# Kernel optimization log

Hardware: AMD Instinct MI355X
Metric: run time of the kernel (lower is better)

## Reference

```python
import math
import jax, jax.numpy as jnp
from jax import lax

D_MODEL = 1024
BATCH = 8
SEQ = 4096
DEPTH = 2

HEAD_DIM = 64
ROPE_THETA = 500000.0
ROPE_FRAC = 4
QBLK = 128
EPS = 1e-6

DIFF_HEADS = 4
DIFF_DC = HEAD_DIM // 2
DIFF_DV = HEAD_DIM
MLSTM_HEADS = 4
MLSTM_DQK = HEAD_DIM
MLSTM_DV = HEAD_DIM
MLSTM_CHUNK = 64
CONV_W = 4
SB_HEADS = 4
SB_D = HEAD_DIM
DSA_HEADS = 4
DSA_D = HEAD_DIM
IDX_HEADS = 8
IDX_D = 32
DSA_TOPK_MAX = 256
N_BRANCH = 4
BRANCH_W = 4 * HEAD_DIM
D_FF = 2816

IN_COLS = (
    ("diff_q", DIFF_HEADS * 2 * DIFF_DC),
    ("diff_k", DIFF_HEADS * 2 * DIFF_DC),
    ("diff_v", DIFF_HEADS * DIFF_DV),
    ("ml_qk", 2 * MLSTM_HEADS * MLSTM_DQK),
    ("ml_v", MLSTM_HEADS * MLSTM_DV),
    ("ml_i", MLSTM_HEADS),
    ("ml_f", MLSTM_HEADS),
    ("ml_o", MLSTM_HEADS * MLSTM_DV),
    ("sb_q", SB_HEADS * SB_D),
    ("sb_k", SB_HEADS * SB_D),
    ("sb_v", SB_HEADS * SB_D),
    ("dsa_q", DSA_HEADS * DSA_D),
    ("dsa_k", DSA_D),
    ("dsa_v", DSA_D),
    ("idx_q", IDX_HEADS * IDX_D),
    ("idx_k", IDX_D),
    ("idx_w", IDX_HEADS),
    ("gates", N_BRANCH * D_MODEL),
)
N_IN = sum(w for _, w in IN_COLS)


def rmsnorm(x, g):
    xf = x.astype(jnp.float32)
    y = xf * lax.rsqrt(jnp.mean(xf * xf, axis=-1, keepdims=True) + EPS)
    return (y * g.astype(jnp.float32)).astype(x.dtype)


def rope(x, pos, rot_dim):
    half = rot_dim // 2
    inv = ROPE_THETA ** (-jnp.arange(half, dtype=jnp.float32) / half)
    ang = pos.astype(jnp.float32)[..., None] * inv
    ang = ang.reshape(ang.shape[:2] + (1,) * (x.ndim - 3) + (half,))
    cos, sin = jnp.cos(ang).astype(x.dtype), jnp.sin(ang).astype(x.dtype)
    x1, x2, rest = x[..., :half], x[..., half:rot_dim], x[..., rot_dim:]
    return jnp.concatenate([x1 * cos - x2 * sin, x1 * sin + x2 * cos, rest], axis=-1)


def split_cols(z):
    out, off = {}, 0
    for name, w in IN_COLS:
        out[name] = z[..., off:off + w]
        off += w
    return out


def causal_mask(q0, q1, strict):
    qpos = jnp.arange(q0, q1)[:, None]
    kpos = jnp.arange(q1)[None, :]
    return (kpos < qpos) if strict else (kpos <= qpos)


def sweep(block_fn, seq):
    return jnp.concatenate([block_fn(q0, q0 + QBLK) for q0 in range(0, seq, QBLK)], axis=1)


def swiglu(h, w_gu, w_down):
    g, u = jnp.split(h @ w_gu, 2, axis=-1)
    return (jax.nn.silu(g) * u) @ w_down


def causal_conv(x, w, b):
    y = lax.conv_general_dilated(x, w[:, None, :].astype(x.dtype), window_strides=(1,),
                                 padding=[(CONV_W - 1, 0)],
                                 dimension_numbers=("NWC", "WIO", "NWC"),
                                 feature_group_count=x.shape[-1])
    return y + b


def diff_attention(c, pos, qk_g, lam_p, head_g, layer_idx):
    B, S, _ = c["diff_q"].shape
    q = c["diff_q"].reshape(B, S, DIFF_HEADS, 2, DIFF_DC)
    k = c["diff_k"].reshape(B, S, DIFF_HEADS, 2, DIFF_DC)
    v = c["diff_v"].reshape(B, S, DIFF_HEADS, DIFF_DV)
    q = rope(rmsnorm(q, qk_g[0]), pos, DIFF_DC // ROPE_FRAC)
    k = rope(rmsnorm(k, qk_g[1]), pos, DIFF_DC // ROPE_FRAC)
    lam_init = 0.8 - 0.6 * math.exp(-0.3 * layer_idx)
    lp = lam_p.astype(jnp.float32)
    lam = jnp.exp(jnp.sum(lp[0] * lp[1])) - jnp.exp(jnp.sum(lp[2] * lp[3])) + lam_init
    scale = DIFF_DC ** -0.5

    def block(q0, q1):
        s = jnp.einsum("bqhcd,bkhcd->bhcqk", q[:, q0:q1], k[:, :q1]).astype(jnp.float32) * scale
        p = jax.nn.softmax(jnp.where(causal_mask(q0, q1, False), s, -jnp.inf), axis=-1)
        a = p[:, :, 0] - lam * p[:, :, 1]
        return jnp.einsum("bhqk,bkhd->bqhd", a.astype(v.dtype), v[:, :q1])

    o = rmsnorm(sweep(block, S), head_g) * (1.0 - lam_init)
    return o.reshape(B, S, DIFF_HEADS * DIFF_DV)


def mlstm_chunkwise(q, k, v, ig, lf):
    B, S, H, DK = q.shape
    DV = v.shape[-1]
    L = MLSTM_CHUNK
    NC = S // L

    def chunks(a):
        a = a.reshape((B, NC, L, H) + a.shape[3:])
        return jnp.moveaxis(a, (1, 3), (0, 2))

    tri = jnp.tril(jnp.ones((L, L), dtype=bool))

    def step(carry, inp):
        C, n, m = carry
        qb, kb, vb, ib, fb = inp
        b = jnp.cumsum(fb, axis=-1)
        dl = jnp.where(tri, b[..., :, None] - b[..., None, :] + ib[..., None, :], -jnp.inf)
        inter = b + m[..., None]
        mt = jnp.maximum(inter, jnp.max(dl, axis=-1))
        dw = jnp.exp(dl - mt[..., None])
        iw = jnp.exp(inter - mt)
        s = jnp.einsum("bhtd,bhsd->bhts", qb, kb) * dw
        num = iw[..., None] * jnp.einsum("bhtd,bhde->bhte", qb, C) + jnp.einsum("bhts,bhse->bhte", s, vb)
        den = iw * jnp.einsum("bhtd,bhd->bht", qb, n) + jnp.sum(s, axis=-1)
        h = num / jnp.maximum(jnp.abs(den), jnp.exp(-mt))[..., None]
        bl = b[..., -1]
        g = bl[..., None] - b + ib
        m_new = jnp.maximum(bl + m, jnp.max(g, axis=-1))
        decay = jnp.exp(bl + m - m_new)
        wk = jnp.exp(g - m_new[..., None])
        C = decay[..., None, None] * C + jnp.einsum("bhs,bhsd,bhse->bhde", wk, kb, vb)
        n = decay[..., None] * n + jnp.einsum("bhs,bhsd->bhd", wk, kb)
        return (C, n, m_new), h

    f32 = jnp.float32
    init = (jnp.zeros((B, H, DK, DV), f32), jnp.zeros((B, H, DK), f32), jnp.zeros((B, H), f32))
    _, hs = lax.scan(step, init, (chunks(q.astype(f32)), chunks(k.astype(f32)), chunks(v.astype(f32)),
                                  chunks(ig), chunks(lf)))
    return jnp.moveaxis(hs, (0, 2), (1, 3)).reshape(B, S, H, DV)


def mlstm(c, conv_w, conv_b, gate_b, head_g):
    B, S, _ = c["ml_v"].shape
    qk = jax.nn.silu(causal_conv(c["ml_qk"], conv_w, conv_b))
    q, k = jnp.split(qk, 2, axis=-1)
    q = q.reshape(B, S, MLSTM_HEADS, MLSTM_DQK) * (MLSTM_DQK ** -0.5)
    k = k.reshape(B, S, MLSTM_HEADS, MLSTM_DQK)
    v = c["ml_v"].reshape(B, S, MLSTM_HEADS, MLSTM_DV)
    gb = gate_b.astype(jnp.float32)
    ig = c["ml_i"].astype(jnp.float32) + gb[0]
    lf = jax.nn.log_sigmoid(c["ml_f"].astype(jnp.float32) + gb[1])
    h = mlstm_chunkwise(q, k, v, ig, lf).astype(c["ml_v"].dtype)
    o = jax.nn.sigmoid(c["ml_o"]).reshape(B, S, MLSTM_HEADS, MLSTM_DV)
    return (o * rmsnorm(h, head_g)).reshape(B, S, MLSTM_HEADS * MLSTM_DV)


def stick_breaking(c):
    B, S, _ = c["sb_q"].shape
    q = c["sb_q"].reshape(B, S, SB_HEADS, SB_D)
    k = c["sb_k"].reshape(B, S, SB_HEADS, SB_D)
    v = c["sb_v"].reshape(B, S, SB_HEADS, SB_D)
    scale = SB_D ** -0.5

    def block(q0, q1):
        z = jnp.einsum("bqhd,bkhd->bhqk", q[:, q0:q1], k[:, :q1]).astype(jnp.float32) * scale
        mask = causal_mask(q0, q1, True)
        log_1m = jnp.where(mask, jax.nn.log_sigmoid(-z), 0.0)
        after = lax.cumsum(log_1m, axis=3, reverse=True) - log_1m
        a = jnp.where(mask, jnp.exp(jax.nn.log_sigmoid(z) + after), 0.0)
        return jnp.einsum("bhqk,bkhd->bqhd", a.astype(v.dtype), v[:, :q1])

    return sweep(block, S).reshape(B, S, SB_HEADS * SB_D)


def dsa(c, pos, qk_g):
    B, S, _ = c["dsa_q"].shape
    q = rope(rmsnorm(c["dsa_q"].reshape(B, S, DSA_HEADS, DSA_D), qk_g[0]), pos, DSA_D // ROPE_FRAC)
    k = rope(rmsnorm(c["dsa_k"], qk_g[1]), pos, DSA_D // ROPE_FRAC)
    v = c["dsa_v"]
    qi = rope(c["idx_q"].reshape(B, S, IDX_HEADS, IDX_D), pos, IDX_D // ROPE_FRAC)
    ki = rope(c["idx_k"], pos, IDX_D // ROPE_FRAC)
    wi = c["idx_w"]
    topk = min(DSA_TOPK_MAX, S // 4)
    scale = DSA_D ** -0.5
    gather = jax.vmap(lambda a, i: a[i])

    def block(q0, q1):
        qpos = jnp.arange(q0, q1)
        r = jax.nn.relu(jnp.einsum("bqhd,bkd->bqhk", qi[:, q0:q1], ki[:, :q1]).astype(jnp.float32))
        score = jnp.einsum("bqh,bqhk->bqk", wi[:, q0:q1].astype(jnp.float32), r)
        score = jnp.where(jnp.arange(q1)[None, None, :] <= qpos[None, :, None], score, -jnp.inf)
        _, sel = lax.top_k(score, min(topk, q1))
        valid = sel <= qpos[None, :, None]
        ks, vs = gather(k, sel), gather(v, sel)
        s = jnp.einsum("bqhd,bqnd->bhqn", q[:, q0:q1], ks).astype(jnp.float32) * scale
        p = jax.nn.softmax(jnp.where(valid[:, None], s, -jnp.inf), axis=-1)
        return jnp.einsum("bhqn,bqnd->bqhd", p.astype(v.dtype), vs)

    return sweep(block, S).reshape(B, S, DSA_HEADS * DSA_D)


def setup_inputs(seed: int = 0) -> dict:
    key = jax.random.key(seed)
    ks = jax.random.split(key, 24)
    nrm = lambda k, shape, s: jax.random.normal(k, shape, jnp.float32) * s
    gain = lambda k, shape: 1.0 + 0.01 * jax.random.normal(k, shape, jnp.float32)
    ml_w = 2 * MLSTM_HEADS * MLSTM_DQK
    i_bias = nrm(ks[10], (DEPTH, MLSTM_HEADS), 0.1)
    f_bias = jnp.linspace(3.0, 6.0, MLSTM_HEADS)[None, :] + nrm(ks[11], (DEPTH, MLSTM_HEADS), 0.1)
    positions = (jnp.arange(SEQ, dtype=jnp.int32)[None, :]
                 + jax.random.randint(ks[1], (BATCH, 1), 0, 1024, dtype=jnp.int32))
    return {
        "x": nrm(ks[0], (BATCH, SEQ, D_MODEL), 1.0),
        "positions": positions,
        "ffn1_norm": gain(ks[2], (DEPTH, D_MODEL)),
        "ffn1_w_gu": nrm(ks[3], (DEPTH, D_MODEL, 2 * D_FF), D_MODEL ** -0.5),
        "ffn1_w_down": nrm(ks[4], (DEPTH, D_FF, D_MODEL), D_FF ** -0.5),
        "mix_norm": gain(ks[5], (DEPTH, D_MODEL)),
        "w_in": nrm(ks[6], (DEPTH, D_MODEL, N_IN), D_MODEL ** -0.5),
        "diff_qk_norm": gain(ks[7], (DEPTH, 2, DIFF_DC)),
        "diff_lambda": nrm(ks[8], (DEPTH, 4, DIFF_DC), 0.1),
        "diff_head_norm": gain(ks[9], (DEPTH, DIFF_DV)),
        "ml_conv_w": nrm(ks[12], (DEPTH, CONV_W, ml_w), CONV_W ** -0.5),
        "ml_conv_b": nrm(ks[13], (DEPTH, ml_w), 0.01),
        "ml_gate_bias": jnp.stack([i_bias, f_bias], axis=1),
        "ml_head_norm": gain(ks[14], (DEPTH, MLSTM_DV)),
        "dsa_qk_norm": gain(ks[15], (DEPTH, 2, DSA_D)),
        "w_branch": nrm(ks[16], (DEPTH, N_BRANCH, BRANCH_W, D_MODEL), BRANCH_W ** -0.5),
        "w_out": nrm(ks[17], (DEPTH, D_MODEL, D_MODEL), D_MODEL ** -0.5),
        "ffn2_norm": gain(ks[18], (DEPTH, D_MODEL)),
        "ffn2_w_gu": nrm(ks[19], (DEPTH, D_MODEL, 2 * D_FF), D_MODEL ** -0.5),
        "ffn2_w_down": nrm(ks[20], (DEPTH, D_FF, D_MODEL), D_FF ** -0.5),
    }


def reference(x, positions, ffn1_norm, ffn1_w_gu, ffn1_w_down, mix_norm, w_in, diff_qk_norm,
              diff_lambda, diff_head_norm, ml_conv_w, ml_conv_b, ml_gate_bias, ml_head_norm,
              dsa_qk_norm, w_branch, w_out, ffn2_norm, ffn2_w_gu, ffn2_w_down):
    B, S, _ = x.shape
    for l in range(DEPTH):
        x = x + 0.5 * swiglu(rmsnorm(x, ffn1_norm[l]), ffn1_w_gu[l], ffn1_w_down[l])
        h = rmsnorm(x, mix_norm[l])
        c = split_cols(h @ w_in[l])
# ... rest of the reference not shown
```

## Files before the change

kernel.hip:

```cpp
#include <hip/hip_runtime.h>
#include <hip/hip_cooperative_groups.h>
#include <cstdio>
#include <cstdint>
namespace cg = cooperative_groups;
#ifndef PROBE_DUP
#define PROBE_DUP 0
#endif
namespace pg8 {
#define PG8_LAS __attribute__((address_space(3)))
typedef unsigned short bf16_t;
typedef short bf16x8 __attribute__((ext_vector_type(8)));
typedef float f32x4 __attribute__((ext_vector_type(4)));
typedef unsigned u32x4 __attribute__((ext_vector_type(4)));
constexpr int BM = 256, BK = 64, HALF = 128, HTB = HALF * BK * 2  , STAGE_BYTES = 8 * HTB, NXCD = 8, WGM = 8;

__host__ __device__ __forceinline__ int lds_byte(int r, int c) { const int st = (r >> 4) * 2 + (c >> 5), rr = r & 15, cc = c & 31, ob = rr * 64 + cc * 2; return st * 1024 + (ob ^ (((ob >> 9) & 1) << 5)); }
__host__ __device__ __forceinline__ void stage_rc(int b, int& R, int& C) { const int st = b / 1024, sb = b % 1024, swz = sb ^ (((sb >> 9) & 1) << 5); R = (st >> 1) * 16 + swz / 64; C = (st & 1) * 32 + (swz % 64) / 2; }
__host__ __device__ __forceinline__ int perm32(int rho) { const int n = rho >> 4, i = rho & 15; return 8 * (i >> 2) + 4 * n + (i & 3); }

struct Unit { int pm, pn; };
struct Gemm { const bf16_t* A; const bf16_t* Bt; int M, N, K; };

struct StaticOrder {
    int nM, nN, nwg, G, c;
// ... 852 lines not shown
            for (int i = 0; i < 8; ++i) dst[i * 72] = (bf16)f2bf(y[i] * wk);
            const u32x4 v = *(const u32x4*)(Z + ((size_t)b * SEQ + t) * ZP + 1280 + h * 64 + d0);
            LAS bf16* vd = VT + (cl * 64 + d0) * 72 + s;
            vd[0] = (bf16)(v.x & 0xffffu); vd[72] = (bf16)(v.x >> 16); vd[144] = (bf16)(v.y & 0xffffu); vd[216] = (bf16)(v.y >> 16);
            vd[288] = (bf16)(v.z & 0xffffu); vd[360] = (bf16)(v.z >> 16); vd[432] = (bf16)(v.w & 0xffffu); vd[504] = (bf16)(v.w >> 16);
        }
    }
    __syncthreads();
    const int cl = wv >> 1, dh = wv & 1, c = ci * 4 + cl;
    f32x16 acc[2];
#pragma unroll
    for (int eb = 0; eb < 2; ++eb)
#pragma unroll
        for (int r = 0; r < 16; ++r) acc[eb][r] = 0.f;
#pragma unroll
    for (int s4 = 0; s4 < 4; ++s4) {
        const s16x8 bk = *(const LAS s16x8*)(KT + (cl * 64 + dh * 32 + r32) * 72 + 16 * s4 + 8 * half);
#pragma unroll
        for (int eb = 0; eb < 2; ++eb) {
            const s16x8 av = *(const LAS s16x8*)(VT + (cl * 64 + eb * 32 + r32) * 72 + 16 * s4 + 8 * half);
            acc[eb] = __builtin_amdgcn_mfma_f32_32x32x16_bf16(av, bk, acc[eb], 0, 0, 0);
        }
    }
    float* ut = UT + ((size_t)(bh * 64 + c) * 64) * 64;
#pragma unroll
    for (int eb = 0; eb < 2; ++eb)
#pragma unroll
        for (int r = 0; r < 16; ++r) { const int e = eb * 32 + 8 * (r >> 2) + 4 * half + (r & 3); ut[e * 64 + dh * 32 + r32] = acc[eb][r]; }
    {
        const LAS bf16* kr = KT + (cl * 64 + dh * 32 + r32) * 72 + half * 32; float sm = 0.f;
#pragma unroll
        for (int i = 0; i < 4; ++i) { const u32x4 x = *(const LAS u32x4*)(kr + 8 * i); sm += (bflo(x.x) + bfhi(x.x)) + (bflo(x.y) + bfhi(x.y)) + (bflo(x.z) + bfhi(x.z)) + (bflo(x.w) + bfhi(x.w)); }
        sm += __shfl_xor(sm, 32);
        if (half == 0) UN[(bh * 64 + c) * 64 + dh * 32 + r32] = sm;
    }
}
__device__ __forceinline__ void mlS_item(const Params& p, int bh, int wv) {
    const int tid = tid_fresh(wv);
    const float* UT = (const float*)(p.ws + WS_UT) + (size_t)bh * 64 * 4096; const float* UN = (const float*)(p.ws + WS_UN) + bh * 4096;
    bf16* CT = (bf16*)(p.ws + WS_CT) + (size_t)bh * 64 * 4096; float* NV = (float*)(p.ws + WS_NV) + bh * 4096; const float* DEC = (const float*)(p.ws + WS_DEC) + bh * 64;
    f32x4 s0 = (f32x4){0.f, 0.f, 0.f, 0.f}, s1 = s0; float ns = 0.f;
#pragma unroll 4
    for (int c = 0; c < 64; ++c) {
        const float dec = DEC[c];
        const f32x4 u0 = *(const f32x4*)(UT + (size_t)c * 4096 + tid * 8), u1 = *(const f32x4*)(UT + (size_t)c * 4096 + tid * 8 + 4);
        u32x4 w; w.x = pk2(s0[0], s0[1]); w.y = pk2(s0[2], s0[3]); w.z = pk2(s1[0], s1[1]); w.w = pk2(s1[2], s1[3]);
        *(u32x4*)(CT + (size_t)c * 4096 + tid * 8) = w;
        s0 = s0 * dec + u0; s1 = s1 * dec + u1;
        if (tid < 64) { NV[c * 64 + tid] = ns; ns = ns * dec + UN[c * 64 + tid]; }
    }
}
__device__ __forceinline__ void mlD_item(const Params& p, int l, int bh, int ci, LAS unsigned char* lds, int wv) {
    const int tid = tid_fresh(wv), lane = tid & 63, half = lane >> 5, r32 = lane & 31, b = bh >> 2, h = bh & 3;
    const bf16* Z = (const bf16*)(p.ws + WS_BIG); const float* MLS = (const float*)(p.ws + WS_MLS); bf16* O1 = (bf16*)(p.ws + WS_O + OB_STRIDE);
    LAS bf16* Qs = (LAS bf16*)lds; LAS bf16* Ks = Qs + 4 * 64 * 72; LAS bf16* VT = Ks + 4 * 64 * 72;
    const float* cw = p.ml_conv_w + (size_t)l * 4 * 512; const float* cb = p.ml_conv_b + (size_t)l * 512;
    __syncthreads();
    {
        const int tt = tid >> 1, hr = tid & 1, cl = tt >> 6, s = tt & 63, t = (ci * 4) * 64 + tt;
#pragma unroll 1
        for (int q8 = 0; q8 < 4; ++q8) {
            const int d0 = hr * 32 + q8 * 8; float y[8];
            ml_conv8(Z, cw, cb, b, t, h * 64 + d0, y);
            u32x4 w; w.x = pk2(y[0] * 0.125f, y[1] * 0.125f); w.y = pk2(y[2] * 0.125f, y[3] * 0.125f); w.z = pk2(y[4] * 0.125f, y[5] * 0.125f); w.w = pk2(y[6] * 0.125f, y[7] * 0.125f);
            *(LAS u32x4*)(Qs + (cl * 64 + s) * 72 + d0) = w;
            ml_conv8(Z, cw, cb, b, t, 256 + h * 64 + d0, y);
            w.x = pk2(y[0], y[1]); w.y = pk2(y[2], y[3]); w.z = pk2(y[4], y[5]); w.w = pk2(y[6], y[7]);
            *(LAS u32x4*)(Ks + (cl * 64 + s) * 72 + d0) = w;
            const u32x4 v = *(const u32x4*)(Z + ((size_t)b * SEQ + t) * ZP + 1280 + h * 64 + d0);
            LAS bf16* vd = VT + (cl * 64 + d0) * 72 + s;
            vd[0] = (bf16)(v.x & 0xffffu); vd[72] = (bf16)(v.x >> 16); vd[144] = (bf16)(v.y & 0xffffu); vd[216] = (bf16)(v.y >> 16);
            vd[288] = (bf16)(v.z & 0xffffu); vd[360] = (bf16)(v.z >> 16); vd[432] = (bf16)(v.w & 0xffffu); vd[504] = (bf16)(v.w >> 16);
        }
    }
    __syncthreads();
    const int cl = wv >> 1, th = wv & 1, c = ci * 4 + cl, tloc = th * 32 + r32, tseq = c * 64 + tloc;
    const int ti = bh * 4096 + tseq;
    const float bs_t = MLS[ti], mt_t = MLS[2 * MLN + ti], iw_t = MLS[4 * MLN + ti];
    s16x8 qf[4];
#pragma unroll
    for (int s4 = 0; s4 < 4; ++s4) qf[s4] = *(const LAS s16x8*)(Qs + (cl * 64 + tloc) * 72 + 16 * s4 + 8 * half);
    f32x16 oacc[2];
#pragma unroll
    for (int eb = 0; eb < 2; ++eb)
#pragma unroll
        for (int r = 0; r < 16; ++r) oacc[eb][r] = 0.f;
    const bf16* CT = (const bf16*)(p.ws + WS_CT) + (size_t)(bh * 64 + c) * 4096;
#pragma unroll
    for (int s4 = 0; s4 < 4; ++s4)
#pragma unroll
        for (int eb = 0; eb < 2; ++eb) { const s16x8 ac = *(const s16x8*)(CT + (eb * 32 + r32) * 64 + 16 * s4 + 8 * half);
            oacc[eb] = __builtin_amdgcn_mfma_f32_32x32x16_bf16(ac, qf[s4], oacc[eb], 0, 0, 0); }
#pragma unroll
    for (int eb = 0; eb < 2; ++eb)
#pragma unroll
        for (int r = 0; r < 16; ++r) oacc[eb][r] *= iw_t;
    float qn = 0.f;
    { const float* nvp = (const float*)(p.ws + WS_NV) + (bh * 64 + c) * 64;
#pragma unroll
      for (int s4 = 0; s4 < 4; ++s4) { const f32x4 n0 = *(const f32x4*)(nvp + 16 * s4 + 8 * half), n1 = *(const f32x4*)(nvp + 16 * s4 + 8 * half + 4);
          const u32x4 qq = __builtin_bit_cast(u32x4, qf[s4]);
          qn += bflo(qq.x) * n0[0] + bfhi(qq.x) * n0[1] + bflo(qq.y) * n0[2] + bfhi(qq.y) * n0[3] + bflo(qq.z) * n1[0] + bfhi(qq.z) * n1[1] + bflo(qq.w) * n1[2] + bfhi(qq.w) * n1[3]; } }
    qn += __shfl_xor(qn, 32);
    float rs = 0.f;
#pragma unroll
    for (int sb = 0; sb < 2; ++sb) {
        if (sb <= th) {
            f32x16 sacc;
#pragma unroll
            for (int r = 0; r < 16; ++r) sacc[r] = 0.f;
#pragma unroll
            for (int s4 = 0; s4 < 4; ++s4) { const s16x8 ak = *(const LAS s16x8*)(Ks + (cl * 64 + sb * 32 + r32) * 72 + 16 * s4 + 8 * half);
                sacc = __builtin_amdgcn_mfma_f32_32x32x16_bf16(ak, qf[s4], sacc, 0, 0, 0); }
            const float* ap = MLS + MLN + bh * 4096 + c * 64 + sb * 32 + 4 * half;
#pragma unroll
            for (int g = 0; g < 4; ++g) { const f32x4 av = *(const f32x4*)(ap + 8 * g);
#pragma unroll
                for (int i = 0; i < 4; ++i) { const int s = sb * 32 + 8 * g + 4 * half + i; const float v = (s <= tloc) ? sacc[4 * g + i] * __expf(bs_t + av[i] - mt_t) : 0.f; sacc[4 * g + i] = v; rs += v; } }
#pragma unroll
            for (int s2 = 0; s2 < 2; ++s2) {
                u32x4 w; w.x = pkbf(sacc[8 * s2], sacc[8 * s2 + 1]); w.y = pkbf(sacc[8 * s2 + 2], sacc[8 * s2 + 3]); w.z = pkbf(sacc[8 * s2 + 4], sacc[8 * s2 + 5]); w.w = pkbf(sacc[8 * s2 + 6], sacc[8 * s2 + 7]);
                const s16x8 pf = __builtin_bit_cast(s16x8, w);
#pragma unroll
                for (int eb = 0; eb < 2; ++eb) {
                    const LAS bf16* vr = VT + (cl * 64 + eb * 32 + r32) * 72 + sb * 32 + 16 * s2 + 4 * half;
                    const u32x2 v0 = *(const LAS u32x2*)vr, v1 = *(const LAS u32x2*)(vr + 8);
                    const u32x4 vv = (u32x4){v0.x, v0.y, v1.x, v1.y};
                    oacc[eb] = __builtin_amdgcn_mfma_f32_32x32x16_bf16(__builtin_bit_cast(s16x8, vv), pf, oacc[eb], 0, 0, 0);
                }
            }
        }
    }
    rs += __shfl_xor(rs, 32);
    const float den = iw_t * qn + rs;
    const float dn = 1.f / fmaxf(fabsf(den), __expf(-mt_t));
    float ss = 0.f;
#pragma unroll
    for (int eb = 0; eb < 2; ++eb)
#pragma unroll
        for (int r = 0; r < 16; ++r) { const float v = oacc[eb][r] * dn; oacc[eb][r] = v; ss = fmaf(v, v, ss); }
    ss += __shfl_xor(ss, 32);
    const float rr = 1.f / sqrtf(ss * (1.f / 64.f) + EPS);
    const size_t tok = (size_t)b * SEQ + tseq;
    const float* hg = p.ml_head_norm + l * 64;
#pragma unroll
    for (int eb = 0; eb < 2; ++eb)
#pragma unroll
        for (int g = 0; g < 4; ++g) { const int e0 = eb * 32 + 8 * g + 4 * half; const f32x4 gg = *(const f32x4*)(hg + e0);
            const u32x2 og = *(const u32x2*)(Z + tok * ZP + 1536 + h * 64 + e0);
            u32x2 w; w.x = pkbf(sigmoidf_(bflo(og.x)) * oacc[eb][4 * g] * rr * gg[0], sigmoidf_(bfhi(og.x)) * oacc[eb][4 * g + 1] * rr * gg[1]);
            w.y = pkbf(sigmoidf_(bflo(og.y)) * oacc[eb][4 * g + 2] * rr * gg[2], sigmoidf_(bfhi(og.y)) * oacc[eb][4 * g + 3] * rr * gg[3]);
            *(u32x2*)(O1 + tok * 256 + h * 64 + e0) = w; }
}
__device__ __forceinline__ unsigned mono_bits(float s) { s = (s == 0.f) ? 0.f : s; const unsigned u = __float_as_uint(s); return (u & 0x80000000u) ? ~u : (u | 0x80000000u); }
__device__ __forceinline__ void dsa_item(const Params& p, int lds_l, int b, int qt, LAS unsigned char* lds, int wv) {
    const int tid = tid_fresh(wv), lane = tid & 63, w = wv, half = lane >> 5, r32 = lane & 31;
    const bf16* Z = (const bf16*)(p.ws + WS_BIG); const float* ZS = (const float*)(p.ws + WS_ZS); const bf16* IK = (const bf16*)(p.ws + WS_IK); bf16* O3 = (bf16*)(p.ws + WS_O + 3 * OB_STRIDE);
    LAS unsigned* hist = (LAS unsigned*)lds + w * 1024;
    LAS unsigned* maskw = (LAS unsigned*)(lds + 32768);
    LAS bf16* KC = (LAS bf16*)(lds + 49152);
    LAS bf16* Kd = (LAS bf16*)(lds + 81920); LAS bf16* VTd = Kd + 64 * 72;
    const size_t tokb = (size_t)b * SEQ; const int tb = qt * 32 + 4 * w;
    const int ntiles = qt + 1, nkeys = ntiles * 32, nchunks = (ntiles + 15) >> 4;
    s16x8 aq0, aq1;
    { const bf16* ap = Z + (tokb + tb + (r32 >> 3)) * ZP + 2816 + (r32 & 7) * 32 + half * 8; aq0 = *(const s16x8*)ap; aq1 = *(const s16x8*)(ap + 16); }
    float wq[4][4];
#pragma unroll
    for (int g = 0; g < 4; ++g) { const f32x4 x = *(const f32x4*)(ZS + (tokb + tb + g) * ZSP + 160 + 4 * half); wq[g][0] = x[0]; wq[g][1] = x[1]; wq[g][2] = x[2]; wq[g][3] = x[3]; }
    unsigned tau[4] = {0u, 0u, 0u, 0u}; int quota[4] = {1 << 30, 1 << 30, 1 << 30, 1 << 30};
    unsigned prefix[4] = {0u, 0u, 0u, 0u}; int krem[4] = {256, 256, 256, 256};
    int base[4] = {0, 0, 0, 0}, eqseen[4] = {0, 0, 0, 0};
    const unsigned lowmask = (1u << r32) - 1u;
#define DSA_SCORES(ktl, sc) do { const LAS bf16* kp_ = KC + ((ktl) * 32 + r32) * 32 + half * 8; \
        const s16x8 b0_ = *(const LAS s16x8*)kp_, b1_ = *(const LAS s16x8*)(kp_ + 16); f32x16 a_ = {0.f, 0.f, 0.f, 0.f, 0.f, 0.f, 0.f, 0.f, 0.f, 0.f, 0.f, 0.f, 0.f, 0.f, 0.f, 0.f}; \
        a_ = __builtin_amdgcn_mfma_f32_32x32x16_bf16(aq0, b0_, a_, 0, 0, 0); a_ = __builtin_amdgcn_mfma_f32_32x32x16_bf16(aq1, b1_, a_, 0, 0, 0); \
        _Pragma("unroll") for (int g_ = 0; g_ < 4; ++g_) { float pt_ = wq[g_][0] * fmaxf(a_[4 * g_], 0.f); pt_ = fmaf(wq[g_][1], fmaxf(a_[4 * g_ + 1], 0.f), pt_); \
            pt_ = fmaf(wq[g_][2], fmaxf(a_[4 * g_ + 2], 0.f), pt_); pt_ = fmaf(wq[g_][3], fmaxf(a_[4 * g_ + 3], 0.f), pt_); sc[g_] = pt_ + __shfl_xor(pt_, 32); } } while (0)
    const int pass0 = (qt >= 8) ? 0 : 4;
#pragma unroll 1
    for (int pass = pass0; pass < 5; ++pass) {
        const int shift = 24 - 8 * pass;
        if (pass < 4) {
#pragma unroll
            for (int i = 0; i < 4; ++i) *(LAS u32x4*)(hist + (i * 64 + lane) * 4) = (u32x4){0u, 0u, 0u, 0u};
        }
        const unsigned pfa = half ? prefix[2] : prefix[0], pfb = half ? prefix[3] : prefix[1];
        const int ta = tb + 2 * half, tbq = ta + 1;
        u32x4 pre[4];
#pragma unroll
        for (int i = 0; i < 4; ++i) { const int kb = (tid * 16 + i * 8192) >> 6; pre[i] = (kb < nkeys) ? *(const u32x4*)((const unsigned char*)(IK + tokb * 32) + tid * 16 + i * 8192) : (u32x4){0u, 0u, 0u, 0u}; }
#pragma unroll 1
        for (int ch = 0; ch < nchunks; ++ch) {
            __syncthreads();
#pragma unroll
            for (int i = 0; i < 4; ++i) *(LAS u32x4*)((LAS unsigned char*)KC + tid * 16 + i * 8192) = pre[i];
            __syncthreads();
            if (ch + 1 < nchunks) {
#pragma unroll
                for (int i = 0; i < 4; ++i) { const int kb = (ch + 1) * 512 + ((tid * 16 + i * 8192) >> 6);
                    pre[i] = (kb < nkeys) ? *(const u32x4*)((const unsigned char*)(IK + (tokb + (size_t)(ch + 1) * 512) * 32) + tid * 16 + i * 8192) : (u32x4){0u, 0u, 0u, 0u}; }
            }
            const int nt = min(16, ntiles - ch * 16);
            if (pass < 4) {
#pragma unroll 2
                for (int ktl = 0; ktl < nt; ++ktl) {
                    float sc[4]; DSA_SCORES(ktl, sc);
                    const int key = (ch * 16 + ktl) * 32 + r32;
                    const unsigned ma = mono_bits(half ? sc[2] : sc[0]), mb = mono_bits(half ? sc[3] : sc[1]);
                    const bool oka = (key <= ta) && (pass == 0 || (ma >> (shift + 8)) == pfa);
                    const bool okb = (key <= tbq) && (pass == 0 || (mb >> (shift + 8)) == pfb);
                    if (oka) __hip_atomic_fetch_add(hist + (2 * half) * 256 + ((ma >> shift) & 255u), 1u, __ATOMIC_RELAXED, __HIP_MEMORY_SCOPE_WORKGROUP);
                    if (okb) __hip_atomic_fetch_add(hist + (2 * half + 1) * 256 + ((mb >> shift) & 255u), 1u, __ATOMIC_RELAXED, __HIP_MEMORY_SCOPE_WORKGROUP);
                }
            } else {
#pragma unroll 1
                for (int ktl = 0; ktl < nt; ++ktl) {
                    float sc[4]; DSA_SCORES(ktl, sc);
                    const int key = (ch * 16 + ktl) * 32 + r32;
#pragma unroll
                    for (int g = 0; g < 4; ++g) {
                        const unsigned m = mono_bits(sc[g]); const bool valid = key <= tb + g;
                        const bool eq = valid && (m == tau[g]);
                        const unsigned beq = (unsigned)__ballot(eq);
                        const int rank = eqseen[g] + __popc(beq & lowmask);
                        const bool sel = valid && ((m > tau[g]) || (eq && rank < quota[g]));
                        const unsigned bsel = (unsigned)__ballot(sel);
                        if (lane == 0) maskw[(4 * w + g) * 128 + ch * 16 + ktl] = bsel;
                        base[g] += __popc(bsel); eqseen[g] += __popc(beq);
                    }
                }
            }
        }
        if (pass < 4) {
            LDS_WAIT();
#pragma unroll
            for (int g = 0; g < 4; ++g) {
                const u32x4 cv = *(const LAS u32x4*)(hist + g * 256 + lane * 4);
                const int c0 = (int)cv.x, c1 = (int)cv.y, c2 = (int)cv.z, c3 = (int)cv.w, tot = c0 + c1 + c2 + c3;
                int v = tot;
#pragma unroll
                for (int d = 1; d < 64; d <<= 1) { const int n = __shfl_down(v, d); if (lane + d < 64) v += n; }
                const int a3 = v - tot, a2 = a3 + c3, a1 = a2 + c2, a0 = a1 + c1; const int k = krem[g];
                int fb = -1, fa = 0;
                if (a3 < k && a3 + c3 >= k) { fb = 3; fa = a3; }
                else if (a2 < k && a2 + c2 >= k) { fb = 2; fa = a2; }
                else if (a1 < k && a1 + c1 >= k) { fb = 1; fa = a1; }
                else if (a0 < k && a0 + c0 >= k) { fb = 0; fa = a0; }
                const unsigned long long mk = __ballot(fb >= 0);
                const int src = (int)__builtin_ctzll(mk | (1ull << 63));
                const int bin = __shfl(4 * lane + fb, src), above = __shfl(fa, src);
                prefix[g] = (prefix[g] << 8) | (unsigned)bin; krem[g] = k - above;
            }
            if (pass == 3) {
#pragma unroll
                for (int g = 0; g < 4; ++g) { tau[g] = prefix[g]; quota[g] = krem[g]; }
            }
        }
    }
    (void)base;
    __syncthreads();
    {
        const float* sgn = p.dsa_qk_norm + lds_l * 128; float gqm = 0.f, gkm = 0.f;
#pragma unroll 2
        for (int i = 0; i < 64; ++i) { gqm = fmaxf(gqm, fabsf(sgn[i])); gkm = fmaxf(gkm, fabsf(sgn[64 + i])); }
        const float coff = 8.f * gqm * gkm;
        const int cb = w & 3, ksp = w >> 2, ql = 8 * cb + (r32 >> 2), hh = r32 & 3;
        s16x8 qf[4];
        { const bf16* qp = Z + (tokb + qt * 32 + ql) * ZP + 2560 + hh * 64 + 8 * half;
#pragma unroll
          for (int s4 = 0; s4 < 4; ++s4) qf[s4] = *(const s16x8*)(qp + 16 * s4); }
        f32x16 oacc[2];
#pragma unroll
        for (int db = 0; db < 2; ++db)
#pragma unroll
            for (int r = 0; r < 16; ++r) oacc[db][r] = 0.f;
        float lsum = 0.f;
        const int nT = (ntiles + 1) >> 1;
        const int skey = tid >> 3, sseg = tid & 7;
        const float* sgp = ZS + (tokb + skey) * ZSP + sseg * 16;
        f32x4 pr[4];
#pragma unroll
        for (int i = 0; i < 4; ++i) pr[i] = *(const f32x4*)(sgp + 4 * i);
#pragma unroll 1
        for (int tT = 0; tT < nT; ++tT) {
            __syncthreads();
            if (sseg < 4) {
                u32x4 w0, w1; w0.x = pkbf(pr[0][0], pr[0][1]); w0.y = pkbf(pr[0][2], pr[0][3]); w0.z = pkbf(pr[1][0], pr[1][1]); w0.w = pkbf(pr[1][2], pr[1][3]);
                w1.x = pkbf(pr[2][0], pr[2][1]); w1.y = pkbf(pr[2][2], pr[2][3]); w1.z = pkbf(pr[3][0], pr[3][1]); w1.w = pkbf(pr[3][2], pr[3][3]);
                *(LAS u32x4*)(Kd + skey * 72 + sseg * 16) = w0; *(LAS u32x4*)(Kd + skey * 72 + sseg * 16 + 8) = w1;
            } else {
                LAS bf16* vd = VTd + ((sseg - 4) * 16) * 72 + skey;
#pragma unroll
                for (int i = 0; i < 4; ++i) { const unsigned a0 = pkbf(pr[i][0], pr[i][1]), a1 = pkbf(pr[i][2], pr[i][3]);
                    vd[(4 * i) * 72] = (bf16)(a0 & 0xffffu); vd[(4 * i + 1) * 72] = (bf16)(a0 >> 16); vd[(4 * i + 2) * 72] = (bf16)(a1 & 0xffffu); vd[(4 * i + 3) * 72] = (bf16)(a1 >> 16); }
            }
            __syncthreads();
            if (tT + 1 < nT) {
#pragma unroll
                for (int i = 0; i < 4; ++i) pr[i] = *(const f32x4*)(sgp + (size_t)(tT + 1) * 64 * ZSP + 4 * i);
            }
            const int st = 2 * tT + ksp;
            if (st < ntiles) {
                const unsigned mw = maskw[ql * 128 + st];
                f32x16 sacc;
#pragma unroll
                for (int r = 0; r < 16; ++r) sacc[r] = 0.f;
#pragma unroll
                for (int s4 = 0; s4 < 4; ++s4) { const s16x8 ak = *(const LAS s16x8*)(Kd + (32 * ksp + r32) * 72 + 16 * s4 + 8 * half);
                    sacc = __builtin_amdgcn_mfma_f32_32x32x16_bf16(ak, qf[s4], sacc, 0, 0, 0); }
#pragma unroll
                for (int r = 0; r < 16; ++r) { const int kbit = 8 * (r >> 2) + 4 * half + (r & 3); const float pe = ((mw >> kbit) & 1u) ? __expf(sacc[r] - coff) : 0.f; sacc[r] = pe; lsum += pe; }
#pragma unroll
                for (int s2 = 0; s2 < 2; ++s2) {
                    u32x4 wp; wp.x = pkbf(sacc[8 * s2], sacc[8 * s2 + 1]); wp.y = pkbf(sacc[8 * s2 + 2], sacc[8 * s2 + 3]); wp.z = pkbf(sacc[8 * s2 + 4], sacc[8 * s2 + 5]); wp.w = pkbf(sacc[8 * s2 + 6], sacc[8 * s2 + 7]);
                    const s16x8 pf = __builtin_bit_cast(s16x8, wp);
#pragma unroll
                    for (int db = 0; db < 2; ++db) {
                        const LAS bf16* vr = VTd + (db * 32 + r32) * 72 + 32 * ksp + 16 * s2 + 4 * half;
                        const u32x2 v0 = *(const LAS u32x2*)vr, v1 = *(const LAS u32x2*)(vr + 8);
                        const u32x4 vv = (u32x4){v0.x, v0.y, v1.x, v1.y};
                        oacc[db] = __builtin_amdgcn_mfma_f32_32x32x16_bf16(__builtin_bit_cast(s16x8, vv), pf, oacc[db], 0, 0, 0);
                    }
                }
            }
        }
        lsum += __shfl_xor(lsum, 32);
        __syncthreads();
        LAS float* xch = (LAS float*)lds + (w & 3) * (33 * 64);
        if (ksp == 1) {
#pragma unroll
            for (int db = 0; db < 2; ++db)
#pragma unroll
                for (int r = 0; r < 16; ++r) xch[(db * 16 + r) * 64 + lane] = oacc[db][r];
            xch[32 * 64 + lane] = lsum;
        }
        __syncthreads();
        if (ksp == 0) {
            const float is = 1.f / (lsum + xch[32 * 64 + lane]);
            bf16* orow = O3 + (tokb + qt * 32 + ql) * 256 + hh * 64;
#pragma unroll
            for (int db = 0; db < 2; ++db)
#pragma unroll
                for (int g = 0; g < 4; ++g) { const int d0 = db * 32 + 8 * g + 4 * half;
                    const float x0 = (oacc[db][4 * g] + xch[(db * 16 + 4 * g) * 64 + lane]) * is, x1 = (oacc[db][4 * g + 1] + xch[(db * 16 + 4 * g + 1) * 64 + lane]) * is;
                    const float x2 = (oacc[db][4 * g + 2] + xch[(db * 16 + 4 * g + 2) * 64 + lane]) * is, x3 = (oacc[db][4 * g + 3] + xch[(db * 16 + 4 * g + 3) * 64 + lane]) * is;
                    u32x2 wo; wo.x = pkbf(x0, x1); wo.y = pkbf(x2, x3); *(u32x2*)(orow + d0) = wo; }
        }
    }
#undef DSA_SCORES
    __syncthreads();
}

constexpr int Q_ML = 32, Q_DIFF = 512, Q_DSA = 1024, Q_SB = 256, Q_TOTAL = Q_ML + Q_DIFF + Q_DSA + Q_SB;
__device__ __forceinline__ Params load_params() {
#if defined(__HIP_DEVICE_COMPILE__)
    const __attribute__((address_space(4))) Params* pp = (const __attribute__((address_space(4))) Params*)__builtin_amdgcn_kernarg_segment_ptr();
    asm volatile("" : "+s"(pp));
    Params r;
    r.x = pp->x; r.pos = pp->pos; r.ffn1_norm = pp->ffn1_norm; r.ffn1_gu = pp->ffn1_gu; r.ffn1_down = pp->ffn1_down; r.mix_norm = pp->mix_norm; r.w_in = pp->w_in; r.diff_qk_norm = pp->diff_qk_norm;
    r.diff_lambda = pp->diff_lambda; r.diff_head_norm = pp->diff_head_norm; r.ml_conv_w = pp->ml_conv_w; r.ml_conv_b = pp->ml_conv_b; r.ml_gate_bias = pp->ml_gate_bias; r.ml_head_norm = pp->ml_head_norm;
    r.dsa_qk_norm = pp->dsa_qk_norm; r.w_branch = pp->w_branch; r.w_out = pp->w_out; r.ffn2_norm = pp->ffn2_norm; r.ffn2_gu = pp->ffn2_gu; r.ffn2_down = pp->ffn2_down; r.out = pp->out; r.ws = pp->ws;
    return r;
#else
    return Params{};
#endif
}
__device__ __forceinline__ int next_item(unsigned* ctr, LAS int* slot, int wv) {
    __syncthreads();
    if (tid_fresh(wv) == 0) *slot = (int)atomicAdd(ctr, 1u);
    __syncthreads();
    return *slot;
}
__device__ __forceinline__ void mixer_phase1(int l, LAS unsigned char* lds, int wv, int co = 0) {
    LAS int* slot = (LAS int*)(lds + LDS_BYTES - 64);
    { const Params p = load_params(); unsigned* ctr = (unsigned*)(p.ws + WS_CTL) + 64 * (4 * l + 0 + co);
      for (;;) { const int it = next_item(ctr, slot, wv); if (it >= Q_DIFF) break; diffm_item(p, l, it & 31, 15 - (it >> 5), lds, wv); } }
    { const Params p = load_params(); unsigned* ctr = (unsigned*)(p.ws + WS_CTL) + 64 * (4 * l + 1 + co);
      for (;;) { const int it = next_item(ctr, slot, wv); if (it >= 512) break; mlB_item(p, l, it & 31, it >> 5, lds, wv); } }
}
__device__ __forceinline__ void mixer_phase2(int l, LAS unsigned char* lds, int wv, int co = 0) {
    LAS int* slot = (LAS int*)(lds + LDS_BYTES - 64);
    { const Params p = load_params(); unsigned* ctr = (unsigned*)(p.ws + WS_CTL) + 64 * (4 * l + 2 + co);
      for (;;) { const int it = next_item(ctr, slot, wv); if (it >= 32 + Q_DSA) break;
          if (it < 32) mlS_item(p, it, wv); else { const int i = it - 32; dsa_item(p, l, i & 7, 127 - (i >> 3), lds, wv); } } }
}
__device__ __forceinline__ void mixer_phase3(int l, LAS unsigned char* lds, int wv, int co = 0) {
    LAS int* slot = (LAS int*)(lds + LDS_BYTES - 64);
    { const Params p = load_params(); unsigned* ctr = (unsigned*)(p.ws + WS_CTL) + 64 * (4 * l + 3 + co);
      for (;;) { const int it = next_item(ctr, slot, wv); if (it >= 512) break; mlD_item(p, l, it & 31, it >> 5, lds, wv); } }
    { const Params p = load_params(); unsigned* ctr = (unsigned*)(p.ws + WS_CTL) + 64 * (8 + l + co);
      for (;;) { const int it = next_item(ctr, slot, wv); if (it >= Q_SB) break; sb_item(p, it >> 3, it & 7, lds, wv); } }
}

#define XB_TMO      128
#define XB_XCNT(j)  (256  + 64 * (j))
#define XB_XSUB(j)  (1280 + 64 * (j))
#define XB_XGEN(j)  (2304 + 64 * (j))
#define XB_TOP      3328
#define XB_TOPGEN   3392
#define XCD_BAR_WORDS 3456
#define XB_SPIN_CAP (1u << 20)
constexpr int CW_BAR = 8192;
__device__ __forceinline__ unsigned xb_ld(unsigned* p)              { return __hip_atomic_load(p, __ATOMIC_RELAXED, __HIP_MEMORY_SCOPE_AGENT); }
__device__ __forceinline__ unsigned xb_add(unsigned* p, unsigned v) { return __hip_atomic_fetch_add(p, v, __ATOMIC_RELAXED, __HIP_MEMORY_SCOPE_AGENT); }
__device__ __forceinline__ unsigned xb_xcc_id() { return (unsigned)__builtin_amdgcn_s_getreg((3 << 11) | 20) & 0xFu; }
#define XB_SPIN(cond, bar) do { unsigned _sp = 0; while (cond) { __builtin_amdgcn_s_sleep(1); \
    if ((++_sp & 255u) == 0u) { if (xb_ld(&(bar)[XB_TMO])) break; if (_sp > XB_SPIN_CAP) { atomicAdd(&(bar)[XB_TMO], 1u); break; } } } } while (0)
__device__ __forceinline__ void xcd_post(int wv) {
    const Params p = load_params(); unsigned* bar = (unsigned*)(p.ws + WS_CTL) + CW_BAR;
    if (tid_fresh(wv) == 0) (void)xb_add(&bar[XB_XCNT(xb_xcc_id())], 1u);
}
__device__ __forceinline__ void xcd_barrier_complete(unsigned* bar, unsigned x, unsigned& nloc, unsigned& nx) {
    const unsigned G = gridDim.x * gridDim.y * gridDim.z;
    unsigned sum, cnt, mine, sp = 0u;
    for (;;) {
        sum = 0u; cnt = 0u; mine = 0u;
#pragma unroll
        for (unsigned j = 0; j < 16; ++j) { const unsigned c = xb_ld(&bar[XB_XCNT(j)]); sum += c; cnt += (c > 0u) ? 1u : 0u; mine = (j == x) ? c : mine; }
        if (sum == G) break;
        __builtin_amdgcn_s_sleep(1);
        if ((++sp & 255u) == 0u) { if (xb_ld(&bar[XB_TMO])) break; if (sp > XB_SPIN_CAP) { atomicAdd(&bar[XB_TMO], 1u); break; } }
    }
    nloc = mine > 0u ? mine : 1u; nx = cnt > 0u ? cnt : 1u;
}
__device__ __forceinline__ void gsync(LAS unsigned char* lds, int wv) {
    asm volatile("s_waitcnt vmcnt(0)" ::: "memory");
    __syncthreads();
    if (tid_fresh(wv) == 0) {
        const Params p = load_params(); unsigned* bar = (unsigned*)(p.ws + WS_CTL) + CW_BAR;
        volatile LAS unsigned* st = (volatile LAS unsigned*)(lds + LDS_BYTES - 32);
        const unsigned x = xb_xcc_id();
        __builtin_amdgcn_s_waitcnt(0);
        unsigned nloc = st[0], nx = st[1];
        if (nloc == 0u) { xcd_barrier_complete(bar, x, nloc, nx); st[0] = nloc; st[1] = nx; }
        const unsigned old = xb_add(&bar[XB_XSUB(x)], 1u);
        const unsigned gen = old / nloc;
        if (old + 1u == (gen + 1u) * nloc) {
            __builtin_amdgcn_fence(__ATOMIC_RELEASE, "agent");
            asm volatile("s_waitcnt vmcnt(0)" ::: "memory");
            const unsigned og = xb_add(&bar[XB_TOP], 1u);
            const unsigned tg = og / nx;
            if (og + 1u == (tg + 1u) * nx) xb_add(&bar[XB_TOPGEN], 1u);
            else XB_SPIN(xb_ld(&bar[XB_TOPGEN]) == tg, bar);
            __builtin_amdgcn_fence(__ATOMIC_ACQUIRE, "agent");
            xb_add(&bar[XB_XGEN(x)], 1u);
            asm volatile("s_waitcnt vmcnt(0)" ::: "memory");
        } else {
            XB_SPIN(xb_ld(&bar[XB_XGEN(x)]) == gen, bar);
            __builtin_amdgcn_fence(__ATOMIC_ACQUIRE, "agent");
            asm volatile("s_waitcnt vmcnt(0)" ::: "memory");
        }
    }
    __syncthreads();
}

#define PH_LOCALS const Params p = load_params(); const int tid = tid_fresh(wv), lane = tid & 63, wave = tid >> 6; const int gw = (int)blockIdx.x * NWAVES + wave, ngw = (int)gridDim.x * NWAVES; \
    (void)lane; (void)gw; (void)ngw; bf16* HN = (bf16*)(p.ws + WS_HN); bf16* BIGB = (bf16*)(p.ws + WS_BIG); (void)HN; (void)BIGB;
template <int l> __device__ __forceinline__ void layer_body(cg::grid_group& grid, LAS unsigned char* lds, const int wv) {
        { PH_LOCALS const unsigned char* wl = p.ws + WS_W + (size_t)l * WL_STRIDE; EpiSwiglu E{BIGB}; run_gemm(lds, HN, (const bf16*)(wl + WL_GU1), T, 2 * FF, D, E, wv); }
        gsync(lds, wv);
#if PROBE_DUP & 8
        { PH_LOCALS const unsigned char* wl = p.ws + WS_W + (size_t)l * WL_STRIDE; EpiSwiglu E{BIGB}; run_gemm(lds, HN, (const bf16*)(wl + WL_GU1), T, 2 * FF, D, E, wv); }
        gsync(lds, wv);
#endif
        { PH_LOCALS const unsigned char* wl = p.ws + WS_W + (size_t)l * WL_STRIDE; EpiResid E{l == 0 ? p.x : p.out, p.out, 0.5f}; run_gemm(lds, BIGB, (const bf16*)(wl + WL_D1), T, D, FF, E, wv); }
        gsync(lds, wv);
        { PH_LOCALS rms_rows(p.out, p.mix_norm + l * D, HN, gw, ngw, lane); }
        gsync(lds, wv);
        { PH_LOCALS const unsigned char* wl = p.ws + WS_W + (size_t)l * WL_STRIDE; EpiZ E{BIGB, (float*)(p.ws + WS_ZS)}; run_gemm(lds, HN, (const bf16*)(wl + WL_INA), T, 3328, D, E, wv); }
        gsync(lds, wv);
        { PH_LOCALS if (gw < 32) ml_prepass(p, l, gw, lane); prep_phase(p, l, gw, ngw, lane); }
        gsync(lds, wv);
        mixer_phase1(l, lds, wv);
#if PROBE_DUP & 1
        gsync(lds, wv); mixer_phase1(l, lds, wv, 16);
#endif
        gsync(lds, wv);
        mixer_phase2(l, lds, wv);
#if PROBE_DUP & 2
        gsync(lds, wv); mixer_phase2(l, lds, wv, 16);
#endif
// ... 77 lines not shown
```

Baseline: 7.911 ms.

## Use 16-bit quantized keys for DSA top-k radix select with exact fallback

The DSA top-k selection now runs a 2-pass radix select on a 16-bit fixed-point quantization of the indexer score instead of 4 passes over the full 32-bit monotone bits. Ties inside the threshold bucket are resolved exactly: up to 128 candidates are stored in LDS and ranked by a pairwise comparison. If a bucket overflows, the whole selection is redone with the original exact 4-pass scheme. The intent is to halve the histogram passes over all keys. It adds LDS usage, moves the exchange buffer, and assumes scores fall in the quantized range, otherwise the fallback path costs extra.

```diff
diff --git a/kernel.hip b/kernel.hip
--- a/kernel.hip
+++ b/kernel.hip
@@ -1028,6 +1028,8 @@
             w.y = pkbf(sigmoidf_(bflo(og.y)) * oacc[eb][4 * g + 2] * rr * gg[2], sigmoidf_(bfhi(og.y)) * oacc[eb][4 * g + 3] * rr * gg[3]);
             *(u32x2*)(O1 + tok * 256 + h * 64 + e0) = w; }
 }
+__device__ __forceinline__ float relu_(float x) { return __builtin_amdgcn_fmed3f(x, 0.f, __builtin_inff()); }
+__device__ __forceinline__ unsigned key16(float s) { const float f = __builtin_amdgcn_fmed3f(floorf(fmaf(s, 512.f, 32768.f)), 0.f, 65535.f); return (unsigned)f; }
 __device__ __forceinline__ unsigned mono_bits(float s) { s = (s == 0.f) ? 0.f : s; const unsigned u = __float_as_uint(s); return (u & 0x80000000u) ? ~u : (u | 0x80000000u); }
 __device__ __forceinline__ void dsa_item(const Params& p, int lds_l, int b, int qt, LAS unsigned char* lds, int wv) {
     const int tid = tid_fresh(wv), lane = tid & 63, w = wv, half = lane >> 5, r32 = lane & 31;
@@ -1043,97 +1045,129 @@
     float wq[4][4];
 #pragma unroll
     for (int g = 0; g < 4; ++g) { const f32x4 x = *(const f32x4*)(ZS + (tokb + tb + g) * ZSP + 160 + 4 * half); wq[g][0] = x[0]; wq[g][1] = x[1]; wq[g][2] = x[2]; wq[g][3] = x[3]; }
-    unsigned tau[4] = {0u, 0u, 0u, 0u}; int quota[4] = {1 << 30, 1 << 30, 1 << 30, 1 << 30};
-    unsigned prefix[4] = {0u, 0u, 0u, 0u}; int krem[4] = {256, 256, 256, 256};
-    int base[4] = {0, 0, 0, 0}, eqseen[4] = {0, 0, 0, 0};
+    unsigned tau[4], prefix[4]; int quota[4], krem[4], eqseen[4]; bool allsel[4];
+    LAS unsigned* cand = (LAS unsigned*)(lds + 100352) + w * 1024;
+    LAS unsigned* oflag = (LAS unsigned*)(lds + LDS_BYTES - 48);
     const unsigned lowmask = (1u << r32) - 1u;
 #define DSA_SCORES(ktl, sc) do { const LAS bf16* kp_ = KC + ((ktl) * 32 + r32) * 32 + half * 8; \
         const s16x8 b0_ = *(const LAS s16x8*)kp_, b1_ = *(const LAS s16x8*)(kp_ + 16); f32x16 a_ = {0.f, 0.f, 0.f, 0.f, 0.f, 0.f, 0.f, 0.f, 0.f, 0.f, 0.f, 0.f, 0.f, 0.f, 0.f, 0.f}; \
         a_ = __builtin_amdgcn_mfma_f32_32x32x16_bf16(aq0, b0_, a_, 0, 0, 0); a_ = __builtin_amdgcn_mfma_f32_32x32x16_bf16(aq1, b1_, a_, 0, 0, 0); \
-        _Pragma("unroll") for (int g_ = 0; g_ < 4; ++g_) { float pt_ = wq[g_][0] * fmaxf(a_[4 * g_], 0.f); pt_ = fmaf(wq[g_][1], fmaxf(a_[4 * g_ + 1], 0.f), pt_); \
-            pt_ = fmaf(wq[g_][2], fmaxf(a_[4 * g_ + 2], 0.f), pt_); pt_ = fmaf(wq[g_][3], fmaxf(a_[4 * g_ + 3], 0.f), pt_); sc[g_] = pt_ + __shfl_xor(pt_, 32); } } while (0)
-    const int pass0 = (qt >= 8) ? 0 : 4;
+        _Pragma("unroll") for (int g_ = 0; g_ < 4; ++g_) { float pt_ = wq[g_][0] * relu_(a_[4 * g_]); pt_ = fmaf(wq[g_][1], relu_(a_[4 * g_ + 1]), pt_); \
+            pt_ = fmaf(wq[g_][2], relu_(a_[4 * g_ + 2]), pt_); pt_ = fmaf(wq[g_][3], relu_(a_[4 * g_ + 3]), pt_); sc[g_] = pt_ + __shfl_xor(pt_, 32); } } while (0)
+    int mode = (qt >= 8) ? 0 : 1;
 #pragma unroll 1
-    for (int pass = pass0; pass < 5; ++pass) {
-        const int shift = 24 - 8 * pass;
-        if (pass < 4) {
-#pragma unroll
-            for (int i = 0; i < 4; ++i) *(LAS u32x4*)(hist + (i * 64 + lane) * 4) = (u32x4){0u, 0u, 0u, 0u};
-        }
-        const unsigned pfa = half ? prefix[2] : prefix[0], pfb = half ? prefix[3] : prefix[1];
-        const int ta = tb + 2 * half, tbq = ta + 1;
-        u32x4 pre[4];
-#pragma unroll
-        for (int i = 0; i < 4; ++i) { const int kb = (tid * 16 + i * 8192) >> 6; pre[i] = (kb < nkeys) ? *(const u32x4*)((const unsigned char*)(IK + tokb * 32) + tid * 16 + i * 8192) : (u32x4){0u, 0u, 0u, 0u}; }
+    for (int attempt = 0; attempt < 2; ++attempt) {
+        const int npass = (qt >= 8) ? (mode ? 4 : 2) : 0;
+#pragma unroll
+        for (int g = 0; g < 4; ++g) { tau[g] = 0u; prefix[g] = 0u; quota[g] = 1 << 30; krem[g] = 256; eqseen[g] = 0; allsel[g] = true; }
+        if (tid == 0) *oflag = 0u;
 #pragma unroll 1
-        for (int ch = 0; ch < nchunks; ++ch) {
-            __syncthreads();
-#pragma unroll
-            for (int i = 0; i < 4; ++i) *(LAS u32x4*)((LAS unsigned char*)KC + tid * 16 + i * 8192) = pre[i];
-            __syncthreads();
-            if (ch + 1 < nchunks) {
-#pragma unroll
-                for (int i = 0; i < 4; ++i) { const int kb = (ch + 1) * 512 + ((tid * 16 + i * 8192) >> 6);
-                    pre[i] = (kb < nkeys) ? *(const u32x4*)((const unsigned char*)(IK + (tokb + (size_t)(ch + 1) * 512) * 32) + tid * 16 + i * 8192) : (u32x4){0u, 0u, 0u, 0u}; }
-            }
-            const int nt = min(16, ntiles - ch * 16);
-            if (pass < 4) {
+        for (int pass = 0; pass <= npass; ++pass) {
+            const bool comp = (pass == npass);
+            const int shift = 8 * (npass - 1 - pass);
+            if (!comp) {
+#pragma unroll
+                for (int i = 0; i < 4; ++i) *(LAS u32x4*)(hist + (i * 64 + lane) * 4) = (u32x4){0u, 0u, 0u, 0u};
+            }
+            const unsigned pfa = half ? prefix[2] : prefix[0], pfb = half ? prefix[3] : prefix[1];
+            const int ta = tb + 2 * half, tbq = ta + 1;
+            u32x4 pre[4];
+#pragma unroll
+            for (int i = 0; i < 4; ++i) { const int kb = (tid * 16 + i * 8192) >> 6; pre[i] = (kb < nkeys) ? *(const u32x4*)((const unsigned char*)(IK + tokb * 32) + tid * 16 + i * 8192) : (u32x4){0u, 0u, 0u, 0u}; }
+#pragma unroll 1
+            for (int ch = 0; ch < nchunks; ++ch) {
+                __syncthreads();
+#pragma unroll
+                for (int i = 0; i < 4; ++i) *(LAS u32x4*)((LAS unsigned char*)KC + tid * 16 + i * 8192) = pre[i];
+                __syncthreads();
+                if (ch + 1 < nchunks) {
+#pragma unroll
+                    for (int i = 0; i < 4; ++i) { const int kb = (ch + 1) * 512 + ((tid * 16 + i * 8192) >> 6);
+                        pre[i] = (kb < nkeys) ? *(const u32x4*)((const unsigned char*)(IK + (tokb + (size_t)(ch + 1) * 512) * 32) + tid * 16 + i * 8192) : (u32x4){0u, 0u, 0u, 0u}; }
+                }
+                const int nt = min(16, ntiles - ch * 16);
+                if (!comp) {
 #pragma unroll 2
-                for (int ktl = 0; ktl < nt; ++ktl) {
-                    float sc[4]; DSA_SCORES(ktl, sc);
-                    const int key = (ch * 16 + ktl) * 32 + r32;
-                    const unsigned ma = mono_bits(half ? sc[2] : sc[0]), mb = mono_bits(half ? sc[3] : sc[1]);
-                    const bool oka = (key <= ta) && (pass == 0 || (ma >> (shift + 8)) == pfa);
-                    const bool okb = (key <= tbq) && (pass == 0 || (mb >> (shift + 8)) == pfb);
-                    if (oka) __hip_atomic_fetch_add(hist + (2 * half) * 256 + ((ma >> shift) & 255u), 1u, __ATOMIC_RELAXED, __HIP_MEMORY_SCOPE_WORKGROUP);
-                    if (okb) __hip_atomic_fetch_add(hist + (2 * half + 1) * 256 + ((mb >> shift) & 255u), 1u, __ATOMIC_RELAXED, __HIP_MEMORY_SCOPE_WORKGROUP);
-                }
-            } else {
+                    for (int ktl = 0; ktl < nt; ++ktl) {
+                        float sc[4]; DSA_SCORES(ktl, sc);
+                        const int key = (ch * 16 + ktl) * 32 + r32;
+                        const float sa = half ? sc[2] : sc[0], sb = half ? sc[3] : sc[1];
+                        const unsigned ma = mode ? mono_bits(sa) : key16(sa), mb = mode ? mono_bits(sb) : key16(sb);
+                        const bool oka = (key <= ta) && (pass == 0 || (ma >> (shift + 8)) == pfa);
+                        const bool okb = (key <= tbq) && (pass == 0 || (mb >> (shift + 8)) == pfb);
+                        if (oka) __hip_atomic_fetch_add(hist + (2 * half) * 256 + ((ma >> shift) & 255u), 1u, __ATOMIC_RELAXED, __HIP_MEMORY_SCOPE_WORKGROUP);
+                        if (okb) __hip_atomic_fetch_add(hist + (2 * half + 1) * 256 + ((mb >> shift) & 255u), 1u, __ATOMIC_RELAXED, __HIP_MEMORY_SCOPE_WORKGROUP);
+                    }
+                } else {
 #pragma unroll 1
-                for (int ktl = 0; ktl < nt; ++ktl) {
-                    float sc[4]; DSA_SCORES(ktl, sc);
-                    const int key = (ch * 16 + ktl) * 32 + r32;
-#pragma unroll
-                    for (int g = 0; g < 4; ++g) {
-                        const unsigned m = mono_bits(sc[g]); const bool valid = key <= tb + g;
-                        const bool eq = valid && (m == tau[g]);
-                        const unsigned beq = (unsigned)__ballot(eq);
-                        const int rank = eqseen[g] + __popc(beq & lowmask);
-                        const bool sel = valid && ((m > tau[g]) || (eq && rank < quota[g]));
-                        const unsigned bsel = (unsigned)__ballot(sel);
-                        if (lane == 0) maskw[(4 * w + g) * 128 + ch * 16 + ktl] = bsel;
-                        base[g] += __popc(bsel); eqseen[g] += __popc(beq);
+                    for (int ktl = 0; ktl < nt; ++ktl) {
+                        float sc[4]; DSA_SCORES(ktl, sc);
+                        const int key = (ch * 16 + ktl) * 32 + r32;
+#pragma unroll
+                        for (int g = 0; g < 4; ++g) {
+                            const unsigned mex = mono_bits(sc[g]); const unsigned m = mode ? mex : key16(sc[g]); const bool valid = key <= tb + g;
+                            const bool eq = valid && (m == tau[g]);
+                            const unsigned beq = (unsigned)__ballot(eq);
+                            const int rank = eqseen[g] + __popc(beq & lowmask);
+                            const bool takeeq = mode ? (rank < quota[g]) : allsel[g];
+                            const bool sel = valid && ((m > tau[g]) || (eq && takeeq));
+                            const unsigned bsel = (unsigned)__ballot(sel);
+                            if (lane == 0) maskw[(4 * w + g) * 128 + ch * 16 + ktl] = bsel;
+                            if (mode == 0 && !allsel[g] && eq && half == 0 && rank < 128) { cand[(g * 128 + rank) * 2] = mex; cand[(g * 128 + rank) * 2 + 1] = (unsigned)key; }
+                            eqseen[g] += __popc(beq);
+                        }
                     }
                 }
             }
-        }
-        if (pass < 4) {
+            if (!comp) {
+                LDS_WAIT();
+#pragma unroll
+                for (int g = 0; g < 4; ++g) {
+                    const u32x4 cv = *(const LAS u32x4*)(hist + g * 256 + lane * 4);
+                    const int c0 = (int)cv.x, c1 = (int)cv.y, c2 = (int)cv.z, c3 = (int)cv.w, tot = c0 + c1 + c2 + c3;
+                    int v = tot;
+#pragma unroll
+                    for (int d = 1; d < 64; d <<= 1) { const int n = __shfl_down(v, d); if (lane + d < 64) v += n; }
+                    const int a3 = v - tot, a2 = a3 + c3, a1 = a2 + c2, a0 = a1 + c1; const int k = krem[g];
+                    int fb = -1, fa = 0, fc = 0;
+                    if (a3 < k && a3 + c3 >= k) { fb = 3; fa = a3; fc = c3; }
+                    else if (a2 < k && a2 + c2 >= k) { fb = 2; fa = a2; fc = c2; }
+                    else if (a1 < k && a1 + c1 >= k) { fb = 1; fa = a1; fc = c1; }
+                    else if (a0 < k && a0 + c0 >= k) { fb = 0; fa = a0; fc = c0; }
+                    const unsigned long long mk = __ballot(fb >= 0);
+                    const int src = (int)__builtin_ctzll(mk | (1ull << 63));
+                    const int bin = __shfl(4 * lane + fb, src), above = __shfl(fa, src), cnt = __shfl(fc, src);
+                    prefix[g] = (prefix[g] << 8) | (unsigned)bin; krem[g] = k - above;
+                    if (pass == npass - 1) { tau[g] = prefix[g]; quota[g] = krem[g]; allsel[g] = (cnt == krem[g]); }
+                }
+            }
+        }
+        if (mode == 0 && npass) {
             LDS_WAIT();
 #pragma unroll
             for (int g = 0; g < 4; ++g) {
-                const u32x4 cv = *(const LAS u32x4*)(hist + g * 256 + lane * 4);
-                const int c0 = (int)cv.x, c1 = (int)cv.y, c2 = (int)cv.z, c3 = (int)cv.w, tot = c0 + c1 + c2 + c3;
-                int v = tot;
-#pragma unroll
-                for (int d = 1; d < 64; d <<= 1) { const int n = __shfl_down(v, d); if (lane + d < 64) v += n; }
-                const int a3 = v - tot, a2 = a3 + c3, a1 = a2 + c2, a0 = a1 + c1; const int k = krem[g];
-                int fb = -1, fa = 0;
-                if (a3 < k && a3 + c3 >= k) { fb = 3; fa = a3; }
-                else if (a2 < k && a2 + c2 >= k) { fb = 2; fa = a2; }
-                else if (a1 < k && a1 + c1 >= k) { fb = 1; fa = a1; }
-                else if (a0 < k && a0 + c0 >= k) { fb = 0; fa = a0; }
-                const unsigned long long mk = __ballot(fb >= 0);
-                const int src = (int)__builtin_ctzll(mk | (1ull << 63));
-                const int bin = __shfl(4 * lane + fb, src), above = __shfl(fa, src);
-                prefix[g] = (prefix[g] << 8) | (unsigned)bin; krem[g] = k - above;
-            }
-            if (pass == 3) {
-#pragma unroll
-                for (int g = 0; g < 4; ++g) { tau[g] = prefix[g]; quota[g] = krem[g]; }
-            }
-        }
-    }
-    (void)base;
+                if (!allsel[g]) {
+                    const int n = eqseen[g], need = quota[g];
+                    if (n > 128) { if (lane == 0) *oflag = 1u; }
+                    else {
+#pragma unroll 1
+                        for (int i0 = 0; i0 < n; i0 += 64) {
+                            const int i = i0 + lane; const bool act = i < n;
+                            const unsigned mi = act ? cand[(g * 128 + i) * 2] : 0u, ki = act ? cand[(g * 128 + i) * 2 + 1] : 0u; int rank = 0;
+#pragma unroll 1
+                            for (int j = 0; j < n; ++j) { const unsigned mj = cand[(g * 128 + j) * 2], kj = cand[(g * 128 + j) * 2 + 1]; rank += ((mj > mi) || (mj == mi && kj < ki)) ? 1 : 0; }
+                            if (act && rank < need) __hip_atomic_fetch_or(maskw + (4 * w + g) * 128 + (ki >> 5), 1u << (ki & 31u), __ATOMIC_RELAXED, __HIP_MEMORY_SCOPE_WORKGROUP);
+                        }
+                    }
+                }
+            }
+        }
+        __syncthreads();
+        const unsigned of = *oflag;
+        __syncthreads();
+        if (mode == 0 && of != 0u) { mode = 1; continue; }
+        break;
+    }
     __syncthreads();
     {
         const float* sgn = p.dsa_qk_norm + lds_l * 128; float gqm = 0.f, gkm = 0.f;
@@ -1202,7 +1236,7 @@
         }
         lsum += __shfl_xor(lsum, 32);
         __syncthreads();
-        LAS float* xch = (LAS float*)lds + (w & 3) * (33 * 64);
+        LAS float* xch = (LAS float*)(lds + 49152) + (w & 3) * (33 * 64);
         if (ksp == 1) {
 #pragma unroll
             for (int db = 0; db < 2; ++db)
```

New measurement: 7.488 ms. 5.3% less time.
